# Kernel tuning notes

Hardware: AMD Instinct MI355X
Metric: run time of the kernel (lower is better)

Reference implementation:

```python
"""Hybrid decoder trunk: DEPTH layers with parallel head groups (Hymba-style).

Each layer: RMSNorm -> ONE combined input projection whose columns are split into
  [diff-attention q | k | v | RG-LRU x-branch | RG-LRU gate-branch]
  head group A: causal differential attention (4 heads, partial rotary on first 1/4 of head dims)
  head group B: Griffin recurrent block (width-4 causal depthwise conv -> RG-LRU scan, times GeLU gate)
  group outputs concatenated -> ONE output projection -> residual add.
Then RMSNorm -> squared-ReLU MLP -> residual add, then a Gemma-3n style per-layer
input embedding: sigmoid(gate(RMSNorm(h))) * (p[l] @ W) added to the residual.
Final RMSNorm.

Inputs: x (BATCH, SEQ, D_MODEL) f32, p (DEPTH, BATCH, SEQ, 256) f32,
positions (BATCH, SEQ) int32, stacked per-layer weights with leading DEPTH axis.
Output: (BATCH, SEQ, D_MODEL).
"""
import math
import jax, jax.numpy as jnp
from jax import lax

D_MODEL = 1024
BATCH = 16
SEQ = 2048
DEPTH = 4

ATTN_WIDTH = D_MODEL // 2
RNN_WIDTH = D_MODEL - ATTN_WIDTH
DIFF_HEAD_DIM = 64
N_DIFF_HEADS = ATTN_WIDTH // (2 * DIFF_HEAD_DIM)
V_HEAD_DIM = 2 * DIFF_HEAD_DIM
ROT_DIM = DIFF_HEAD_DIM // 4
ROPE_THETA = 500000.0
LRU_BLOCK = 64
N_LRU_BLOCKS = RNN_WIDTH // LRU_BLOCK
CONV_WIDTH = 4
LRU_C = 8.0
D_FF = 4 * D_MODEL
PLE_DIM = 256
Q_BLOCK = 128
EPS = 1e-6
IN_WIDTH = 3 * ATTN_WIDTH + 2 * RNN_WIDTH


def rms_norm(x, g):
    xf = x.astype(jnp.float32)
    y = xf * lax.rsqrt(jnp.mean(xf * xf, axis=-1, keepdims=True) + EPS)
    return (y * g.astype(jnp.float32)).astype(x.dtype)


def partial_rope(x, positions):
    half = ROT_DIM // 2
    inv_freq = ROPE_THETA ** (-jnp.arange(half, dtype=jnp.float32) * 2.0 / ROT_DIM)
    ang = positions.astype(jnp.float32)[..., None] * inv_freq
    cos = jnp.cos(ang)[:, :, None, None, :]
    sin = jnp.sin(ang)[:, :, None, None, :]
    xr = x[..., :ROT_DIM].astype(jnp.float32)
    x1, x2 = xr[..., :half], xr[..., half:]
    rot = jnp.concatenate([x1 * cos - x2 * sin, x2 * cos + x1 * sin], axis=-1)
    return jnp.concatenate([rot.astype(x.dtype), x[..., ROT_DIM:]], axis=-1)


def diff_attention(q, k, v, lam):
    B, S = q.shape[0], q.shape[1]
    nb = S // Q_BLOCK
    scale = DIFF_HEAD_DIM ** -0.5
    qb = q.reshape(B, nb, Q_BLOCK, N_DIFF_HEADS, 2, DIFF_HEAD_DIM).transpose(1, 0, 2, 3, 4, 5)
    q_idx = jnp.arange(S).reshape(nb, Q_BLOCK)
    k_idx = jnp.arange(S)

    def block(args):
        q_blk, qi = args
        s = jnp.einsum('bqhcd,bkhcd->bhcqk', q_blk, k).astype(jnp.float32) * scale
        mask = qi[:, None] >= k_idx[None, :]
        s = jnp.where(mask, s, -jnp.inf)
        pr = jax.nn.softmax(s, axis=-1)
        attn = pr[:, :, 0] - lam * pr[:, :, 1]
        return jnp.einsum('bhqk,bkhe->bqhe', attn.astype(v.dtype), v)

    out = lax.map(block, (qb, q_idx))
    return out.transpose(1, 0, 2, 3, 4).reshape(B, S, N_DIFF_HEADS, V_HEAD_DIM)


def causal_depthwise_conv(x, w, b):
    y = lax.conv_general_dilated(
        x, w[:, None, :].astype(x.dtype), window_strides=(1,),
        padding=[(CONV_WIDTH - 1, 0)],
        dimension_numbers=('NWC', 'WIO', 'NWC'),
        feature_group_count=x.shape[-1])
    return y + b


def rg_lru(x, w_a, b_a, w_x, b_x, lam_param):
    B, S, _ = x.shape
    xb = x.reshape(B, S, N_LRU_BLOCKS, LRU_BLOCK)
    r = jax.nn.sigmoid((jnp.einsum('bsgi,gij->bsgj', xb, w_a).reshape(B, S, RNN_WIDTH) + b_a).astype(jnp.float32))
    i = jax.nn.sigmoid((jnp.einsum('bsgi,gij->bsgj', xb, w_x).reshape(B, S, RNN_WIDTH) + b_x).astype(jnp.float32))
    log_a = -LRU_C * r * jax.nn.softplus(-lam_param.astype(jnp.float32))
    a = jnp.exp(log_a)
    b = jnp.sqrt(-jnp.expm1(2.0 * log_a)) * (i * x.astype(jnp.float32))

    def combine(left, right):
        a_l, b_l = left
        a_r, b_r = right
        return a_l * a_r, a_r * b_l + b_r

    _, h = lax.associative_scan(combine, (a, b), axis=1)
    return h.astype(x.dtype)


def setup_inputs(seed: int = 0) -> dict:
    key = jax.random.key(seed)
    ks = jax.random.split(key, 24)
    f32 = jnp.float32
    nrm = lambda k, shape, s: jax.random.normal(k, shape, f32) * s
    gain = lambda k, shape: 1.0 + 0.05 * jax.random.normal(k, shape, f32)
    a0 = jax.random.uniform(ks[15], (DEPTH, RNN_WIDTH), f32, 0.9, 0.999)
    s0 = a0 ** (1.0 / LRU_C)
    lru_lambda = jnp.log(s0) - jnp.log1p(-s0)
    positions = jnp.broadcast_to(jnp.arange(SEQ, dtype=jnp.int32)[None, :], (BATCH, SEQ))
    return {
        'x': nrm(ks[0], (BATCH, SEQ, D_MODEL), 1.0),
        'p': nrm(ks[1], (DEPTH, BATCH, SEQ, PLE_DIM), 1.0),
        'positions': positions,
        'w_in': nrm(ks[2], (DEPTH, D_MODEL, IN_WIDTH), D_MODEL ** -0.5),
        'w_out': nrm(ks[3], (DEPTH, D_MODEL, D_MODEL), D_MODEL ** -0.5),
        'g_mix': gain(ks[4], (DEPTH, D_MODEL)),
        'g_subln': gain(ks[5], (DEPTH, V_HEAD_DIM)),
        'lam_q': nrm(ks[6], (DEPTH, 2, DIFF_HEAD_DIM), 0.1),
        'lam_k': nrm(ks[7], (DEPTH, 2, DIFF_HEAD_DIM), 0.1),
        'conv_w': nrm(ks[8], (DEPTH, CONV_WIDTH, RNN_WIDTH), CONV_WIDTH ** -0.5),
        'conv_b': nrm(ks[9], (DEPTH, RNN_WIDTH), 0.01),
        'w_gate_a': nrm(ks[10], (DEPTH, N_LRU_BLOCKS, LRU_BLOCK, LRU_BLOCK), LRU_BLOCK ** -0.5),
        'b_gate_a': nrm(ks[11], (DEPTH, RNN_WIDTH), 0.01),
        'w_gate_x': nrm(ks[12], (DEPTH, N_LRU_BLOCKS, LRU_BLOCK, LRU_BLOCK), LRU_BLOCK ** -0.5),
        'b_gate_x': nrm(ks[13], (DEPTH, RNN_WIDTH), 0.01),
        'lru_lambda': lru_lambda,
        'g_mlp': gain(ks[14], (DEPTH, D_MODEL)),
        'w_mlp_in': nrm(ks[16], (DEPTH, D_MODEL, D_FF), D_MODEL ** -0.5),
        'w_mlp_out': nrm(ks[17], (DEPTH, D_FF, D_MODEL), D_FF ** -0.5),
        'g_ple': gain(ks[18], (DEPTH, D_MODEL)),
        'w_ple_gate': nrm(ks[19], (DEPTH, D_MODEL, D_MODEL), D_MODEL ** -0.5),
        'w_ple_proj': nrm(ks[20], (DEPTH, PLE_DIM, D_MODEL), PLE_DIM ** -0.5),
        'g_final': gain(ks[21], (D_MODEL,)),
    }


def reference(x, p, positions, w_in, w_out, g_mix, g_subln, lam_q, lam_k, conv_w, conv_b,
              w_gate_a, b_gate_a, w_gate_x, b_gate_x, lru_lambda, g_mlp, w_mlp_in, w_mlp_out,
              g_ple, w_ple_gate, w_ple_proj, g_final):
    B, S, _ = x.shape
    h = x
    A, R = ATTN_WIDTH, RNN_WIDTH
    for l in range(DEPTH):
        hn = rms_norm(h, g_mix[l])
        proj = hn @ w_in[l]
        q, k, v, xr, gr = jnp.split(proj, [A, 2 * A, 3 * A, 3 * A + R], axis=-1)
        q = partial_rope(q.reshape(B, S, N_DIFF_HEADS, 2, DIFF_HEAD_DIM), positions)
        k = partial_rope(k.reshape(B, S, N_DIFF_HEADS, 2, DIFF_HEAD_DIM), positions)
        v = v.reshape(B, S, N_DIFF_HEADS, V_HEAD_DIM)
        lam_init = 0.8 - 0.6 * math.exp(-0.3 * l)
        dots = jnp.sum(lam_q[l].astype(jnp.float32) * lam_k[l].astype(jnp.float32), axis=-1)
        lam = jnp.exp(dots[0]) - jnp.exp(dots[1]) + lam_init
        o = diff_attention(q, k, v, lam)
        o = (rms_norm(o, g_subln[l]) * (1.0 - lam_init)).reshape(B, S, A)
        xc = causal_depthwise_conv(xr, conv_w[l], conv_b[l])
        y = rg_lru(xc, w_gate_a[l], b_gate_a[l], w_gate_x[l], b_gate_x[l], lru_lambda[l])
        y = y * jax.nn.gelu(gr)
        h = h + jnp.concatenate([o, y], axis=-1) @ w_out[l]
        hm = rms_norm(h, g_mlp[l])
        h = h + jnp.square(jax.nn.relu(hm @ w_mlp_in[l])) @ w_mlp_out[l]
        gate = jax.nn.sigmoid(rms_norm(h, g_ple[l]) @ w_ple_gate[l])
        h = h + gate * (p[l] @ w_ple_proj[l])
    return rms_norm(h, g_final)
```

## Files before the change

### kernel.hip

```cpp
#include <hip/hip_runtime.h>
#include <cstdio>
#include <cstdint>
__device__ __forceinline__ int tid_opaque() { int t = threadIdx.x; asm volatile("" : "+v"(t)); return t; }
namespace pg8 {
#define PG8_LAS __attribute__((address_space(3)))
typedef unsigned short bf16_t;
typedef short bf16x8 __attribute__((ext_vector_type(8)));
typedef float f32x4 __attribute__((ext_vector_type(4)));
typedef unsigned u32x4 __attribute__((ext_vector_type(4)));
constexpr int BM = 256, BK = 64, HALF = 128, HTB = HALF * BK * 2  , STAGE_BYTES = 8 * HTB, NXCD = 8, WGM = 8;

__host__ __device__ __forceinline__ int lds_byte(int r, int c) { const int st = (r >> 4) * 2 + (c >> 5), rr = r & 15, cc = c & 31, ob = rr * 64 + cc * 2; return st * 1024 + (ob ^ (((ob >> 9) & 1) << 5)); }
__host__ __device__ __forceinline__ void stage_rc(int b, int& R, int& C) { const int st = b / 1024, sb = b % 1024, swz = sb ^ (((sb >> 9) & 1) << 5); R = (st >> 1) * 16 + swz / 64; C = (st & 1) * 32 + (swz % 64) / 2; }
__host__ __device__ __forceinline__ int perm32(int rho) { const int n = rho >> 4, i = rho & 15; return 8 * (i >> 2) + 4 * n + (i & 3); }

struct Unit { int pm, pn; };
struct Gemm { const bf16_t* A; const bf16_t* Bt; int M, N, K; };

struct StaticOrder {
    int nM, nN, nwg, G, c;
    __host__ __device__ void init(int M, int N, int G_, int c_) { nM = M / BM; nN = N / BM; nwg = nM * nN; G = G_; c = c_; }
    __host__ __device__ bool next(int i, Unit& u) const {
        const long L = (long)i * G + c; if (L >= nwg) return false;
        int wgid = (int)L; { const int q = nwg / NXCD, r = nwg % NXCD, xcd = wgid % NXCD, off = wgid / NXCD; wgid = (xcd < r ? xcd * (q + 1) : r * (q + 1) + (xcd - r) * q) + off; }
// ... 413 lines not shown
    VRD(1); SBAR(); GAPA(C0=__builtin_amdgcn_mfma_f32_32x32x16_bf16(kf[2],qr[1],C0,0,0,0),   P0[10],P0[11],P0[12],P0[13], pw1[0]=PKW(P0,8), pw1[1]=PKW(P0,10), pw1); \
    VRD(5); SBAR(); GAPA(C1=__builtin_amdgcn_mfma_f32_32x32x16_bf16(kf[3],qr[1],C1,0,0,0),   P0[14],P0[15],P1[0],P1[1],   pw1[2]=PKW(P0,12),pw1[3]=PKW(P0,14), pw1); \
    VRD(2); SBAR(); GAPA(C0=__builtin_amdgcn_mfma_f32_32x32x16_bf16(kf[4],qr[2],C0,0,0,0),   P1[2],P1[3],P1[4],P1[5],     pw2[0]=PKW(P1,0), pw2[1]=PKW(P1,2), pw2); \
    VRD(6); SBAR(); GAPA(C1=__builtin_amdgcn_mfma_f32_32x32x16_bf16(kf[5],qr[2],C1,0,0,0),   P1[6],P1[7],P1[8],P1[9],     pw2[2]=PKW(P1,4), pw2[3]=PKW(P1,6), pw2); \
    VRD(3); SBAR(); GAPA(C0=__builtin_amdgcn_mfma_f32_32x32x16_bf16(kf[6],qr[3],C0,0,0,0),   P1[10],P1[11],P1[12],P1[13], pw3[0]=PKW(P1,8), pw3[1]=PKW(P1,10), pw3); \
    VRD(7); SBAR(); GAPA(C1=__builtin_amdgcn_mfma_f32_32x32x16_bf16(kf[7],qr[3],C1,0,0,0),   P1[14],P1[15],0.f,0.f,       pw3[2]=PKW(P1,12),pw3[3]=PKW(P1,14), pw3); \
    l_reg+=sacc; \
    if(GK){DMA_K((t)+3,sl_cur);} if(GV){DMA_V((t)+1,sl_next);} \
    CMASK(C0,C1,t); \
    { float a=MX3(C0[0],C0[1],C1[0]),b=MX3(C0[2],C0[3],C1[1]); a=MX3(a,C1[2],C1[3]); \
      _Pragma("unroll") for(int r=4;r<16;r+=4){a=MX3(a,C0[r],C0[r+1]);b=MX3(b,C0[r+2],C0[r+3]);a=MX3(a,C1[r],C1[r+1]);b=MX3(b,C1[r+2],C1[r+3]);} \
      float rm=__builtin_fmaxf(a,b); { auto rr=__builtin_amdgcn_permlane32_swap(__float_as_uint(rm),__float_as_uint(rm),false,false); rm=__builtin_fmaxf(__uint_as_float(rr[0]),__uint_as_float(rr[1])); } \
      resc=false; \
      if(__builtin_expect(__any(rm>(float)THRL),0)){ const float dl=__builtin_fmaxf(rm,0.f); mhat+=dl; \
        _Pragma("unroll") for(int r=0;r<16;++r){C0[r]-=dl;C1[r]-=dl;} \
        _Pragma("unroll") for(int r=0;r<16;++r)negm[r]=-mhat; asm volatile("":"+v"(negm)); \
        const float f=__builtin_amdgcn_exp2f(-dl); l_reg*=f; if(hi==0)wsf[r32]=f; resc=true; } } \
    SBAR(); \
    GAPB(o[0]=__builtin_amdgcn_mfma_f32_32x32x16_bf16(PAF(0),VFR(0),o[0],0,0,0), C0,0); \
    GAPB(o[1]=__builtin_amdgcn_mfma_f32_32x32x16_bf16(PAF(0),VFR(4),o[1],0,0,0), C0,4); \
    KRD(GL,0); GAPB(o[0]=__builtin_amdgcn_mfma_f32_32x32x16_bf16(PAF(1),VFR(1),o[0],0,0,0), C0,8); \
    KRD(GL,1); GAPB(o[1]=__builtin_amdgcn_mfma_f32_32x32x16_bf16(PAF(1),VFR(5),o[1],0,0,0), C0,12); \
    KRD(GL,2); GAPB(o[0]=__builtin_amdgcn_mfma_f32_32x32x16_bf16(PAF(2),VFR(2),o[0],0,0,0), C1,0); \
    KRD(GL,3); GAPB(o[1]=__builtin_amdgcn_mfma_f32_32x32x16_bf16(PAF(2),VFR(6),o[1],0,0,0), C1,4); \
    GAPB(o[0]=__builtin_amdgcn_mfma_f32_32x32x16_bf16(PAF(3),VFR(3),o[0],0,0,0), C1,8); \
    GAPB(o[1]=__builtin_amdgcn_mfma_f32_32x32x16_bf16(PAF(3),VFR(7),o[1],0,0,0), C1,12); \
    }while(0)
  int t=1;
  #undef CMASK
  #define CMASK(P0,P1,t) do{}while(0)
  for(;t+5<NT;t+=2){
    STEP(pB0,pB1,pA0,pA1,t,true,true,true);     WAIT_BAR(2); RESC(); ROT();
    STEP(pA0,pA1,pB0,pB1,t+1,true,true,true);   WAIT_BAR(2); RESC(); ROT();
  }
  #undef CMASK
  #define CMASK(P0,P1,t) do{int jb_=(t)-(NT-4); if(jb_>=0)cmask(P0,P1,jb_,qrel,hi);}while(0)
  #define ENDW(tt) do{ if((tt)+3<NT){WAIT_BAR(2);} else if((tt)+2<NT){WAIT_BAR(1);} else {WAIT_BAR(0);} }while(0)
  for(;t+1<NT;t+=2){
    STEP(pB0,pB1,pA0,pA1,t,(t+3<NT),(t+1<NT),(t+1<NT));       ENDW(t);   RESC(); ROT();
    STEP(pA0,pA1,pB0,pB1,t+1,(t+4<NT),(t+2<NT),(t+2<NT));     ENDW(t+1); RESC(); ROT();
  }
  STEP(pB0,pB1,pA0,pA1,NT-1,false,false,false); RESC();
  { float sacc=pB0[0]+pB0[1]; _Pragma("unroll") for(int r=2;r<16;++r)sacc+=pB0[r]; _Pragma("unroll") for(int r=0;r<16;++r)sacc+=pB1[r]; l_reg+=sacc;
    pw0=(u32x4){PKW(pB0,0),PKW(pB0,2),PKW(pB0,4),PKW(pB0,6)};pw1=(u32x4){PKW(pB0,8),PKW(pB0,10),PKW(pB0,12),PKW(pB0,14)};pw2=(u32x4){PKW(pB1,0),PKW(pB1,2),PKW(pB1,4),PKW(pB1,6)};pw3=(u32x4){PKW(pB1,8),PKW(pB1,10),PKW(pB1,12),PKW(pB1,14)};
    SBAR(); pv(o,vb0+sl_cur,PAF(0),PAF(1),PAF(2),PAF(3)); }
  #undef PKW
  #undef PAF
  #undef VFR
  #undef PIN
  #undef MX3
  #undef GAPA
  #undef GAPB
  #undef EX
  #undef VRD
  #undef KRD
  #undef STEP
  #undef ENDW
  {auto rr=__builtin_amdgcn_permlane32_swap(__float_as_uint(l_reg),__float_as_uint(l_reg),false,false);l_reg=__uint_as_float(rr[0])+__uint_as_float(rr[1]);}
  if(hi==0)wsf[32+r32]=l_reg;asm volatile("s_waitcnt lgkmcnt(0)":::"memory");
  float rli[16];
  #pragma unroll
  for(int r=0;r<16;++r)rli[r]=__builtin_amdgcn_rcpf(wsf[32+crow(r,hi)]);
  bf16*Ow=Oh+(long)(q0+wid*QBLK)*PO;
  { bf16*stg=(bf16*)(shm+LDS_OST)+wid*2048;
    #pragma unroll
    for(int r=0;r<16;++r){const int orow=crow(r,hi);
      #pragma unroll
      for(int d0=0;d0<2;++d0)stg[orow*64+d0*32+r32]=__float2bfloat16(o[d0][r]*rli[r]);}
    asm volatile("s_waitcnt lgkmcnt(0)":::"memory");
    #pragma unroll
    for(int i=0;i<4;++i){const int row=i*8+(lane>>3),ch=lane&7; const u32x4 v=*(const u32x4*)(stg+row*64+ch*8); ATTN_STORE16(Ow+(long)row*PO+ch*8,v);} }
  asm volatile("s_waitcnt lgkmcnt(0)\n\ts_barrier":::"memory");
  #undef DMA_K
  #undef DMA_V
  #undef CMASK
  #undef START
  #undef RESC
  #undef ROT
}
constexpr int ATTN_LDS_BYTES=LDS_BYTES;
#undef SBAR
#undef WAIT_BAR
}
#include <hip/hip_cooperative_groups.h>
namespace cg = cooperative_groups;
constexpr int NWAVES = 8;
constexpr int BATCH = 16, SEQ = 2048, D = 1024, DEPTH = 4, FF = 4096, PLE = 256, INW = 2560, AW = 512, RW = 512;
constexpr int M = BATCH * SEQ;
constexpr size_t MiB = 1u << 20;
constexpr size_t WS_CS = 1 * MiB;
constexpr size_t WS_SSQ0 = 3 * MiB, WS_SSQ1 = 5 * MiB;
constexpr size_t WS_W = 8 * MiB, W_LAYER = 25 * MiB + 512 * 1024;
constexpr size_t WO_IN = 0, WO_OUT = 5 * MiB, WO_W1 = 7 * MiB, WO_W2 = 15 * MiB, WO_PG = 23 * MiB, WO_PP = 25 * MiB;
constexpr size_t WS_P16 = 110 * MiB;
constexpr size_t WS_XB0 = 126 * MiB;
constexpr size_t WS_R = 190 * MiB;
constexpr size_t WS_PROJ = WS_R;
constexpr size_t WS_OV = WS_R + 160 * MiB;
constexpr size_t WS_AO = WS_R + 224 * MiB;
constexpr size_t WS_HB = WS_R;
constexpr size_t WS_XBF = WS_R + 64 * MiB;
constexpr size_t WS_PP = WS_R;
constexpr size_t WS_END = WS_R + 288 * MiB;
static_assert(WS_W + DEPTH * W_LAYER <= WS_P16 && WS_P16 + (size_t)M * PLE * 2 <= WS_XB0 && WS_XB0 + (size_t)M * D * 2 <= WS_R && WS_HB + (size_t)M * FF * 2 <= WS_END, "d_ws map");
constexpr int RING_BYTES = 131072;
constexpr int LDS_BYTES = 147456;

#define GAS __attribute__((address_space(1)))
#define LAS __attribute__((address_space(3)))
typedef unsigned short bf16;
typedef unsigned v4u __attribute__((ext_vector_type(4)));
typedef float f32x4 __attribute__((ext_vector_type(4)));
typedef short bf16x8 __attribute__((ext_vector_type(8)));
#define LDS_WAIT() asm volatile("s_waitcnt lgkmcnt(0)" ::: "memory")
#define VM_WAIT() asm volatile("s_waitcnt vmcnt(0)" ::: "memory")
__device__ __forceinline__ unsigned f2bf(float f) { unsigned u = __builtin_bit_cast(unsigned, f); return (u + 0x7fffu + ((u >> 16) & 1u)) >> 16; }
__device__ __forceinline__ unsigned pk2(float lo, float hi) { unsigned r; asm("v_cvt_pk_bf16_f32 %0, %1, %2" : "=v"(r) : "v"(lo), "v"(hi)); return r; }
__device__ __forceinline__ float bf2f(unsigned short v) { return __uint_as_float((unsigned)v << 16); }
__device__ __forceinline__ float sigmoid_f(float x) { return __builtin_amdgcn_rcpf(1.f + __builtin_amdgcn_exp2f(-1.4426950408889634f * x)); }

typedef GAS unsigned gu32;
#define RLX_AGENT __ATOMIC_RELAXED, __HIP_MEMORY_SCOPE_AGENT
#define XB_TMO      128
#define XB_XCNT(j)  (256  + 64 * (j))
#define XB_XSUB(j)  (1280 + 64 * (j))
#define XB_XGEN(j)  (2304 + 64 * (j))
#define XB_TOP      3328
#define XB_TOPGEN   3392
#define XCD_BAR_WORDS 3456
#define XB_SPIN_CAP (1u << 18)

__device__ __forceinline__ unsigned xb_ld(unsigned* p)              { return __hip_atomic_load(p, __ATOMIC_RELAXED, __HIP_MEMORY_SCOPE_AGENT); }
__device__ __forceinline__ unsigned xb_add(unsigned* p, unsigned v) { return __hip_atomic_fetch_add(p, v, __ATOMIC_RELAXED, __HIP_MEMORY_SCOPE_AGENT); }
__device__ __forceinline__ unsigned xb_xcc_id() { return (unsigned)__builtin_amdgcn_s_getreg((3 << 11) | 20) & 0xFu; }
#define XB_SPIN(cond, bar) do { unsigned _sp = 0; while (cond) { __builtin_amdgcn_s_sleep(1); \
    if ((++_sp & 255u) == 0u) { if (xb_ld(&(bar)[XB_TMO])) break; if (_sp > XB_SPIN_CAP) { atomicAdd(&(bar)[XB_TMO], 1u); break; } } } } while (0)

struct XcdBarrier {
    unsigned* bar; unsigned x;
    volatile LAS unsigned* st;
};

__device__ __forceinline__ XcdBarrier xcd_barrier_post(unsigned* bar, volatile LAS unsigned* st) {
    XcdBarrier b; b.bar = bar; b.x = xb_xcc_id(); b.st = st;
    if (threadIdx.x == 0) (void)xb_add(&bar[XB_XCNT(b.x)], 1u);
    return b;
}
__device__ __forceinline__ void xcd_barrier_complete(unsigned* bar, unsigned x, unsigned& nloc, unsigned& nx) {
    const unsigned G = gridDim.x * gridDim.y * gridDim.z;
    unsigned sum, cnt, mine, sp = 0u;
    for (;;) {
        sum = 0u; cnt = 0u; mine = 0u;
#pragma unroll
        for (unsigned j = 0; j < 16; ++j) { const unsigned c = xb_ld(&bar[XB_XCNT(j)]); sum += c; cnt += (c > 0u) ? 1u : 0u; mine = (j == x) ? c : mine; }
        if (sum == G) break;
        __builtin_amdgcn_s_sleep(1);
        if ((++sp & 255u) == 0u) { if (xb_ld(&bar[XB_TMO])) break; if (sp > XB_SPIN_CAP) { atomicAdd(&bar[XB_TMO], 1u); break; } }
    }
    nloc = mine > 0u ? mine : 1u; nx = cnt > 0u ? cnt : 1u;
}

__device__ __forceinline__ void xcd_barrier(const XcdBarrier& b) {
    asm volatile("s_waitcnt vmcnt(0)" ::: "memory");
    __syncthreads();
    if (threadIdx.x == 0) {
        unsigned* bar = b.bar;
        __builtin_amdgcn_s_waitcnt(0);
        unsigned nloc = b.st[0], nx = b.st[1];
        if (nloc == 0u) { xcd_barrier_complete(bar, b.x, nloc, nx); b.st[0] = nloc; b.st[1] = nx; }
        const unsigned old = xb_add(&bar[XB_XSUB(b.x)], 1u);
        const unsigned gen = old / nloc;
        if (old + 1u == (gen + 1u) * nloc) {
            __builtin_amdgcn_fence(__ATOMIC_RELEASE, "agent");
            asm volatile("s_waitcnt vmcnt(0)" ::: "memory");
            const unsigned og = xb_add(&bar[XB_TOP], 1u);
            const unsigned tg = og / nx;
            if (og + 1u == (tg + 1u) * nx) xb_add(&bar[XB_TOPGEN], 1u);
            else XB_SPIN(xb_ld(&bar[XB_TOPGEN]) == tg, bar);
            __builtin_amdgcn_fence(__ATOMIC_ACQUIRE, "agent");
            xb_add(&bar[XB_XGEN(b.x)], 1u);
            asm volatile("s_waitcnt vmcnt(0)" ::: "memory");
        } else {
            XB_SPIN(xb_ld(&bar[XB_XGEN(b.x)]) == gen, bar);
            __builtin_amdgcn_fence(__ATOMIC_ACQUIRE, "agent");
            asm volatile("s_waitcnt vmcnt(0)" ::: "memory");
        }
    }
    __syncthreads();
}

struct Frame {
    LAS unsigned char* lds;
    LAS const unsigned long long* tab;
};
struct Who { int tid, lane, wave, vcu, G; };
__device__ __forceinline__ Who who() { Who w; w.tid = tid_opaque(); w.lane = w.tid & 63; w.wave = __builtin_amdgcn_readfirstlane(w.tid >> 6);
    int bx = blockIdx.x, G = gridDim.x; asm volatile("" : "+s"(bx), "+s"(G)); w.G = G; w.vcu = (G % 8 == 0) ? (bx % 8) * (G / 8) + bx / 8 : bx; return w; }
__device__ __forceinline__ int opaque_s(int v) { asm volatile("" : "+s"(v)); return v; }
__device__ __forceinline__ const void* ptab(LAS const unsigned long long* tab, int k) {
    const unsigned long long v = tab[k]; const unsigned lo = __builtin_amdgcn_readfirstlane((unsigned)v), hi = __builtin_amdgcn_readfirstlane((unsigned)(v >> 32));
    return (const void*)(((unsigned long long)hi << 32) | lo);
}
#define FIN(k) ((const float*)ptab(F.tab, (k)))
#define FOUT() ((float*)ptab(F.tab, 23))
#define FWS(off) ((unsigned char*)ptab(F.tab, 24) + (off))
enum { I_X = 0, I_P, I_POS, I_WIN, I_WOUT, I_GMIX, I_GSUBLN, I_LAMQ, I_LAMK, I_CONVW, I_CONVB, I_WGA, I_BGA, I_WGX, I_BGX, I_LRULAM, I_GMLP, I_WMLPIN, I_WMLPOUT, I_GPLE, I_WPLEGATE, I_WPLEPROJ, I_GFINAL };

__device__ __forceinline__ float wave_sum(float v) {
#pragma unroll
    for (int o = 1; o < 64; o <<= 1) v += __shfl_xor(v, o);
    return v;
}
__device__ __forceinline__ void p0_transpose_item(const float* W, const float* gain, int K, int N, bf16* WT, LAS float* scr, int item, int lane) {
    const int nblk = N / 32, kb = item / nblk, nb = item % nblk, k0 = 64 * kb, n0 = 32 * nb;
    const int c = lane & 7;
    float v[32];
#pragma unroll
    for (int i = 0; i < 32; ++i) v[i] = W[(size_t)(k0 + 2 * i + (lane >> 5)) * N + n0 + (lane & 31)];
    f32x4 ga = {1.f, 1.f, 1.f, 1.f}, gb = ga;
    if (gain) { ga = *(const f32x4*)(gain + k0 + 8 * c); gb = *(const f32x4*)(gain + k0 + 8 * c + 4); }
#pragma unroll
    for (int i = 0; i < 32; ++i) scr[(2 * i + (lane >> 5)) * 33 + (lane & 31)] = v[i];
    LDS_WAIT(); asm volatile("" ::: "memory");
#pragma unroll
    for (int j = 0; j < 4; ++j) { const int n = (lane >> 3) + 8 * j; const LAS float* s = scr + (8 * c) * 33 + n;
        v4u o; o.x = pk2(s[0 * 33] * ga.x, s[1 * 33] * ga.y); o.y = pk2(s[2 * 33] * ga.z, s[3 * 33] * ga.w); o.z = pk2(s[4 * 33] * gb.x, s[5 * 33] * gb.y); o.w = pk2(s[6 * 33] * gb.z, s[7 * 33] * gb.w);
        *(GAS v4u*)(WT + (size_t)(n0 + n) * K + k0 + 8 * c) = o; }
    LDS_WAIT(); asm volatile("" ::: "memory");
}
__device__ __forceinline__ void p0_prologue(Frame& F) {
    const Who W = who();
    LAS float* scr = (LAS float*)(F.lds + W.wave * 16384);
    const int gw = W.vcu * NWAVES + W.wave, NGW = W.G * NWAVES;
    unsigned char* ws = FWS(0);
    const float *w_in = FIN(I_WIN), *w_out = FIN(I_WOUT), *w_mlp_in = FIN(I_WMLPIN), *w_mlp_out = FIN(I_WMLPOUT), *w_ple_gate = FIN(I_WPLEGATE), *w_ple_proj = FIN(I_WPLEPROJ), *g_mix = FIN(I_GMIX), *g_mlp = FIN(I_GMLP), *g_ple = FIN(I_GPLE);
    constexpr int I_IN = (D / 64) * (INW / 32), I_OUT = (D / 64) * (D / 32), I_1 = (D / 64) * (FF / 32), I_2 = (FF / 64) * (D / 32), I_PG = I_OUT, I_PP = (PLE / 64) * (D / 32);
    constexpr int PER_L = I_IN + I_OUT + I_1 + I_2 + I_PG + I_PP;
    for (int it = gw; it < DEPTH * PER_L; it += NGW) {
        const int l = it / PER_L; int r = it % PER_L; bf16* wl = (bf16*)(ws + WS_W + (size_t)l * W_LAYER);
        if (r < I_IN) { p0_transpose_item(w_in + (size_t)l * D * INW, g_mix + l * D, D, INW, (bf16*)((unsigned char*)wl + WO_IN), scr, r, W.lane); continue; } r -= I_IN;
        if (r < I_OUT) { p0_transpose_item(w_out + (size_t)l * D * D, nullptr, D, D, (bf16*)((unsigned char*)wl + WO_OUT), scr, r, W.lane); continue; } r -= I_OUT;
        if (r < I_1) { p0_transpose_item(w_mlp_in + (size_t)l * D * FF, g_mlp + l * D, D, FF, (bf16*)((unsigned char*)wl + WO_W1), scr, r, W.lane); continue; } r -= I_1;
        if (r < I_2) { p0_transpose_item(w_mlp_out + (size_t)l * FF * D, nullptr, FF, D, (bf16*)((unsigned char*)wl + WO_W2), scr, r, W.lane); continue; } r -= I_2;
        if (r < I_PG) { p0_transpose_item(w_ple_gate + (size_t)l * D * D, g_ple + l * D, D, D, (bf16*)((unsigned char*)wl + WO_PG), scr, r, W.lane); continue; } r -= I_PG;
        p0_transpose_item(w_ple_proj + (size_t)l * PLE * D, nullptr, PLE, D, (bf16*)((unsigned char*)wl + WO_PP), scr, r, W.lane);
    }
    const float* x_ = FIN(I_X); bf16* XB1_ = (bf16*)FOUT(); float* SSQ1_ = (float*)(ws + WS_SSQ1); float* CS_ = (float*)(ws + WS_CS); const int* pos_ = (const int*)FIN(I_POS);
#pragma unroll 4
    for (int m = gw; m < M; m += NGW) {
        const GAS f32x4* xr = (const GAS f32x4*)(x_ + (size_t)m * D) + W.lane;
        GAS unsigned long long* o8 = (GAS unsigned long long*)(XB1_ + (size_t)m * D) + W.lane; float s = 0.f;
#pragma unroll
        for (int j = 0; j < 4; ++j) { const f32x4 v = xr[64 * j]; s += (v.x * v.x + v.y * v.y) + (v.z * v.z + v.w * v.w);
            o8[64 * j] = (unsigned long long)pk2(v.x, v.y) | ((unsigned long long)pk2(v.z, v.w) << 32); }
        s = wave_sum(s);
        if (W.lane < 16) SSQ1_[(size_t)m * 16 + W.lane] = (W.lane == 0) ? s : 0.f;
    }
}
__device__ __forceinline__ void convert_p(Frame& F, int l) {
    const Who W = who();
    const float* src = FIN(I_P) + (size_t)l * M * PLE; bf16* P16_ = (bf16*)FWS(WS_P16);
#pragma unroll 4
    for (size_t e = (size_t)W.vcu * NWAVES * 64 + W.tid; e < (size_t)M * PLE / 8; e += (size_t)W.G * NWAVES * 64) {
        const f32x4 a = *(const GAS f32x4*)(src + e * 8), b = *(const GAS f32x4*)(src + e * 8 + 4);
        v4u o; o.x = pk2(a.x, a.y); o.y = pk2(a.z, a.w); o.z = pk2(b.x, b.y); o.w = pk2(b.z, b.w);
        *(GAS v4u*)(P16_ + e * 8) = o; }
}
__device__ __forceinline__ void final_norm(Frame& F) {
    const Who W = who();
    const int gw = W.vcu * NWAVES + W.wave, NGW = W.G * NWAVES;
    const float* SSQ1_ = (const float*)FWS(WS_SSQ1); float* O_ = FOUT(); const float* gf_ = FIN(I_GFINAL); const bf16* XBF_ = (const bf16*)FWS(WS_XBF);
#pragma unroll 4
    for (int m = gw; m < M; m += NGW) {
        const float rs = pg8::row_rs(SSQ1_, m);
        const GAS unsigned long long* hr = (const GAS unsigned long long*)(XBF_ + (size_t)m * D) + W.lane; GAS f32x4* orow = (GAS f32x4*)(O_ + (size_t)m * D) + W.lane; const GAS f32x4* gr = (const GAS f32x4*)gf_ + W.lane;
#pragma unroll
        for (int j = 0; j < 4; ++j) { const unsigned long long w8 = hr[64 * j]; const unsigned lo = (unsigned)w8, hi = (unsigned)(w8 >> 32); const f32x4 g = gr[64 * j];
            const f32x4 v = {pg8::bf_lo(lo), pg8::bf_hi(lo), pg8::bf_lo(hi), pg8::bf_hi(hi)}; orow[64 * j] = v * rs * g; }
    }
}

__device__ __forceinline__ void lru_item(Frame& F, int l, int item) {
    const int b = item >> 4, g = (item >> 1) & 7, hf = item & 1;
    const int tid_ = tid_opaque(), lane = tid_ & 63, w = __builtin_amdgcn_readfirstlane(tid_ >> 6), r = lane & 15, q = lane >> 4;
// ... 103 lines not shown
                const float A0 = __shfl(Al, r), A1 = __shfl(Al, r + 16), A2 = __shfl(Al, r + 32);
                const float H0 = __shfl(Hl, r), H1 = __shfl(Hl, r + 16), H2 = __shfl(Hl, r + 32), H3 = __shfl(Hl, r + 48), A3 = __shfl(Al, r + 48);
                const float c0 = hrun[n], c1 = A0 * c0 + H0, c2 = A1 * c1 + H1, c3 = A2 * c2 + H2, c4 = A3 * c3 + H3;
                hrun[n] = c4;
                float h = (q == 0) ? c0 : (q == 1) ? c1 : (q == 2) ? c2 : c3;
#pragma unroll
                for (int i = 0; i < 4; ++i) { h = a[i] * h + bb[i]; const float gv = bf2f(gq[n][i]);
                    const float ge = gv * sigmoid_f(1.5957691216057308f * (gv + 0.044715f * gv * gv * gv));
                    ycol[(size_t)(ts + 4 * q + i) * D + 16 * n] = (bf16)(pk2(h * ge, 0.f) & 0xffffu); }
            }
            cur[0] = nxt[0]; cur[1] = nxt[1];
        }
    }
    __syncthreads();
}

__device__ __forceinline__ void attn_post(Frame& F, int l, int b, int h, int qb, float lam, float oscale) {
    const int tid_ = tid_opaque(), lane = tid_ & 63, wave_ = __builtin_amdgcn_readfirstlane(tid_ >> 6), rsub = lane >> 4, e8 = (lane & 15) * 8;
    const float* gs = FIN(I_GSUBLN) + l * 128 + e8; const bf16* OV_ = (const bf16*)FWS(WS_OV); bf16* AO_ = (bf16*)FWS(WS_AO); const f32x4 g0 = *(const f32x4*)gs, g1 = *(const f32x4*)(gs + 4);
    const size_t rowbase = (size_t)b * SEQ + qb * 256 + wave_ * 32;
#pragma unroll 4
    for (int it = 0; it < 8; ++it) { const size_t row = rowbase + it * 4 + rsub;
        const v4u a = *(const GAS v4u*)(OV_ + row * D + h * 256 + e8), c = *(const GAS v4u*)(OV_ + row * D + h * 256 + 128 + e8);
        f32x4 d0 = {pg8::bf_lo(a.x) - lam * pg8::bf_lo(c.x), pg8::bf_hi(a.x) - lam * pg8::bf_hi(c.x), pg8::bf_lo(a.y) - lam * pg8::bf_lo(c.y), pg8::bf_hi(a.y) - lam * pg8::bf_hi(c.y)};
        f32x4 d1 = {pg8::bf_lo(a.z) - lam * pg8::bf_lo(c.z), pg8::bf_hi(a.z) - lam * pg8::bf_hi(c.z), pg8::bf_lo(a.w) - lam * pg8::bf_lo(c.w), pg8::bf_hi(a.w) - lam * pg8::bf_hi(c.w)};
        float ss = pg8::sumsq8(d0, d1);
        ss += __shfl_xor(ss, 1); ss += __shfl_xor(ss, 2); ss += __shfl_xor(ss, 4); ss += __shfl_xor(ss, 8);
        const float rs = __builtin_amdgcn_rsqf(ss * (1.f / 128.f) + 1e-6f) * oscale;
        d0 = d0 * rs * g0; d1 = d1 * rs * g1;
        v4u o; o.x = pk2(d0.x, d0.y); o.y = pk2(d0.z, d0.w); o.z = pk2(d1.x, d1.y); o.w = pk2(d1.z, d1.w);
        *(GAS v4u*)(AO_ + row * D + h * 128 + e8) = o; }
}

struct Args { const void* in[23]; float* out; unsigned char* ws; int ph_lo, ph_hi; };
constexpr int N_PHASES = 2 + 6 * DEPTH;
__global__ void __launch_bounds__(NWAVES * 64, 2) hymba_fwd(Args args) {
    extern __shared__ __attribute__((aligned(16))) unsigned char lds[];
    cg::grid_group grid = cg::this_grid();
    Frame F;
    F.lds = (LAS unsigned char*)lds;
    { LAS unsigned long long* tabw = (LAS unsigned long long*)(F.lds + RING_BYTES + 1024);
      if (threadIdx.x == 0) {
#pragma unroll
          for (int k = 0; k < 23; ++k) tabw[k] = (unsigned long long)args.in[k];
          tabw[23] = (unsigned long long)args.out; tabw[24] = (unsigned long long)args.ws; }
      F.tab = tabw; }
    __syncthreads();
    const int lo = args.ph_lo, hi = args.ph_hi;
#define IN(k) (lo <= (k) && (k) < hi)
#define SEAM(k) do { if (IN(k) && IN((k) + 1)) xcd_barrier(bar); } while (0)

    if (blockIdx.x == 0) { unsigned* bw = (unsigned*)args.ws; for (int u = threadIdx.x; u < XCD_BAR_WORDS; u += NWAVES * 64) bw[u] = 0u; }
    if (threadIdx.x < 2) ((volatile LAS unsigned*)(F.lds + RING_BYTES + 2048))[threadIdx.x] = 0u;
    if (IN(0)) { p0_prologue(F); }
    grid.sync();
    XcdBarrier bar = xcd_barrier_post((unsigned*)args.ws, (volatile LAS unsigned*)(F.lds + RING_BYTES + 2048));

#pragma unroll 1
    for (int l_ = 0; l_ < DEPTH; ++l_) {
        const int pb = 1 + 6 * l_;
        if (IN(pb + 0)) {
            const Who W = who(); const int l = opaque_s(l_);
            unsigned char* ws = FWS(0); const unsigned char* wl = ws + WS_W + (size_t)l * W_LAYER;
            pg8::Gemm g{(const bf16*)FOUT(), (const bf16*)(wl + WO_IN), M, INW, D}; pg8::StaticOrder S; S.init(M, INW, W.G, opaque_s((int)blockIdx.x));
            pg8::EpiIn E{(bf16*)(ws + WS_PROJ), INW, (const float*)(ws + WS_SSQ1), (const int*)FIN(I_POS), attn_body::C2};
            pg8::gemm_phase<pg8::EpiIn, pg8::StaticOrder, true, true>(F.lds, g, S, E);
        }
        SEAM(pb + 0);
        if (IN(pb + 1)) {
            const Who W = who(); const int l = opaque_s(l_);
            float lam, oscale;
            { const float* lq = FIN(I_LAMQ) + l * 128; const float* lk = FIN(I_LAMK) + l * 128;
              const float d0 = wave_sum(lq[W.lane] * lk[W.lane]), d1 = wave_sum(lq[64 + W.lane] * lk[64 + W.lane]);
              const float li = 0.8f - 0.6f * __expf(-0.3f * (float)l); lam = __expf(d0) - __expf(d1) + li; oscale = 1.f - li; }
#if defined(PROBE_ATTN2)
            for (int rep_ = 0; rep_ < 2; ++rep_)
#endif
            for (int item = W.vcu; item < 256; item += W.G) {
                const int bh = item >> 2, s = item & 3, b = bh >> 2, h = bh & 3;
                const attn_body::bf16* pj = (const attn_body::bf16*)((const bf16*)FWS(WS_PROJ) + (size_t)b * SEQ * INW); attn_body::bf16* ov = (attn_body::bf16*)((bf16*)FWS(WS_OV) + (size_t)b * SEQ * D);
#pragma unroll 1
                for (int k = 0; k < 2; ++k) { const int qb = k ? 7 - s : s;
#pragma unroll 1
                    for (int j = 0; j < 4; ++j) { const int c = j >> 1, vh = j & 1;
                        attn_body::attn_unit<8>(qb, pj + (h * 2 + c) * 64, pj + AW + (h * 2 + c) * 64, pj + 2 * AW + h * 128 + vh * 64, ov + h * 256 + c * 128 + vh * 64, (char*)lds); }
                    VM_WAIT(); __syncthreads(); __builtin_amdgcn_fence(__ATOMIC_ACQUIRE, "agent"); VM_WAIT();
                    attn_post(F, l, b, h, qb, lam, oscale);
                }
            }
            __syncthreads();
#if defined(PROBE_LRU2)
            for (int rep_ = 0; rep_ < 2; ++rep_)
#endif
            for (int item = W.vcu; item < 256; item += W.G) lru_item(F, l, item);
        }
        SEAM(pb + 1);
        if (IN(pb + 2)) {
            const Who W = who(); const int l = opaque_s(l_);
            unsigned char* ws = FWS(0); const unsigned char* wl = ws + WS_W + (size_t)l * W_LAYER;
            pg8::Gemm g{(const bf16*)(ws + WS_AO), (const bf16*)(wl + WO_OUT), M, D, D}; pg8::StaticOrder S; S.init(M, D, W.G, opaque_s((int)blockIdx.x));
            pg8::EpiRes E{(const bf16*)FOUT(), (bf16*)(ws + WS_XB0), (float*)(ws + WS_SSQ0)};
            pg8::gemm_phase<pg8::EpiRes, pg8::StaticOrder, true, true>(F.lds, g, S, E);
        }
        SEAM(pb + 2);
        if (IN(pb + 3)) {
            const Who W = who(); const int l = opaque_s(l_);
            convert_p(F, l);
            unsigned char* ws = FWS(0); const unsigned char* wl = ws + WS_W + (size_t)l * W_LAYER;
            pg8::Gemm g{(const bf16*)(ws + WS_XB0), (const bf16*)(wl + WO_W1), M, FF, D}; pg8::StaticOrder S; S.init(M, FF, W.G, opaque_s((int)blockIdx.x));
            pg8::EpiMlpIn E{(bf16*)(ws + WS_HB), FF, (const float*)(ws + WS_SSQ0)};
            pg8::gemm_phase<pg8::EpiMlpIn, pg8::StaticOrder, true, true>(F.lds, g, S, E);
        }
        SEAM(pb + 3);
        if (IN(pb + 4)) {
            const Who W = who(); const int l = opaque_s(l_);
            unsigned char* ws = FWS(0); const unsigned char* wl = ws + WS_W + (size_t)l * W_LAYER;
            pg8::Gemm g{(const bf16*)(ws + WS_HB), (const bf16*)(wl + WO_W2), M, D, FF}; pg8::StaticOrder S; S.init(M, D, W.G, opaque_s((int)blockIdx.x));
            pg8::EpiRes E{(const bf16*)(ws + WS_XB0), (bf16*)(ws + WS_XB0), (float*)(ws + WS_SSQ0)};
            pg8::gemm_phase<pg8::EpiRes, pg8::StaticOrder, true, true>(F.lds, g, S, E);
        }
        SEAM(pb + 4);
        if (IN(pb + 5)) {
            const Who W = who(); const int l = opaque_s(l_);
            { unsigned char* ws = FWS(0); const unsigned char* wl = ws + WS_W + (size_t)l * W_LAYER;
              pg8::Gemm g{(const bf16*)(ws + WS_P16), (const bf16*)(wl + WO_PP), M, D, opaque_s(PLE)}; pg8::StaticOrder S; S.init(M, D, W.G, opaque_s((int)blockIdx.x));
              pg8::EpiPlain E{(bf16*)(ws + WS_PP), D};
              pg8::gemm_phase<pg8::EpiPlain, pg8::StaticOrder, true, true>(F.lds, g, S, E); }
            VM_WAIT(); __syncthreads();
            { unsigned char* ws = FWS(0); const unsigned char* wl = ws + WS_W + (size_t)l * W_LAYER;
              pg8::Gemm g{(const bf16*)(ws + WS_XB0), (const bf16*)(wl + WO_PG), M, D, D}; pg8::StaticOrder S; S.init(M, D, W.G, opaque_s((int)blockIdx.x));
              pg8::EpiPle E{(const bf16*)(ws + WS_XB0), (l == DEPTH - 1) ? (bf16*)(ws + WS_XBF) : (bf16*)FOUT(), (const float*)(ws + WS_SSQ0), (float*)(ws + WS_SSQ1), (const bf16*)(ws + WS_PP)};
              pg8::gemm_phase<pg8::EpiPle, pg8::StaticOrder, true, true>(F.lds, g, S, E); }
        }
        SEAM(pb + 5);
    }
    if (IN(N_PHASES - 1)) final_norm(F);
#undef IN
#undef SEAM
}

extern "C" void kernel_launch(void* const* d_in, const int* in_sizes, int n_in, void* d_out, int out_size, void* d_ws, size_t ws_size, hipStream_t stream) {
    static int grid = 0;
    if (grid == 0) {
        if (n_in != 23 || in_sizes[0] != M * D || out_size != M * D || ws_size < WS_END) { fprintf(stderr, "kernel_launch: unexpected shapes: n_in %d in0 %d out %d ws %zu (need %zu); nothing launched\n", n_in, n_in > 0 ? in_sizes[0] : -1, out_size, ws_size, (size_t)WS_END); grid = -1; return; }
        int dev = 0, cus = 0, per_cu = 0;
        if (hipGetDevice(&dev) != hipSuccess || hipDeviceGetAttribute(&cus, hipDeviceAttributeMultiprocessorCount, dev) != hipSuccess) { grid = -1; return; }
        if (hipFuncSetAttribute((const void*)hymba_fwd, hipFuncAttributeMaxDynamicSharedMemorySize, LDS_BYTES) != hipSuccess) { fprintf(stderr, "kernel_launch: hipFuncSetAttribute failed\n"); grid = -1; return; }
        if (hipOccupancyMaxActiveBlocksPerMultiprocessor(&per_cu, (const void*)hymba_fwd, NWAVES * 64, LDS_BYTES) != hipSuccess || per_cu < 1) { fprintf(stderr, "kernel_launch: occupancy query reports %d\n", per_cu); per_cu = 1; }
        (void)hipGetLastError();
        grid = cus * per_cu;
    }
    if (grid < 0) return;
    Args a{};
    for (int i = 0; i < 23; ++i) a.in[i] = d_in[i];
    a.out = (float*)d_out; a.ws = (unsigned char*)d_ws;
#ifndef MK_CUTS
    a.ph_lo = 0; a.ph_hi = N_PHASES;
    void* kargs[] = {&a};
    hipError_t e = hipLaunchCooperativeKernel((const void*)hymba_fwd, dim3(grid), dim3(NWAVES * 64), kargs, LDS_BYTES, stream);
    if (e != hipSuccess) fprintf(stderr, "kernel_launch: cooperative launch failed: %s (grid %d)\n", hipGetErrorString(e), grid);
#else
    for (int ph = 0; ph < N_PHASES; ++ph) { a.ph_lo = ph; a.ph_hi = ph + 1; void* kargs[] = {&a};
        hipError_t e = hipLaunchCooperativeKernel((const void*)hymba_fwd, dim3(grid), dim3(NWAVES * 64), kargs, LDS_BYTES, stream);
        if (e != hipSuccess) { fprintf(stderr, "kernel_launch: launch %d failed: %s\n", ph, hipGetErrorString(e)); break; } }
#endif
}
```

Measured before the change: 5.327 ms.

## Compute full 128-wide V head per attention unit instead of two 64-wide halves

Adds an attention unit that processes the full 128-dim V head in one pass, so QK^T scores, softmax and K loads are computed once per (component, q-block) rather than twice for each V half. The PV product now accumulates four 32-column output tiles, with V staged in larger LDS slots and output written in two halves through the Q staging buffer. This removes the redundant QK^T and exp work and K traffic, at the cost of more accumulator registers and LDS, which may lower occupancy. The pointer table helper is also changed to go through a global address-space cast.

```diff
diff --git a/kernel.hip b/kernel.hip
--- a/kernel.hip
+++ b/kernel.hip
@@ -519,6 +519,187 @@
 #undef SBAR
 #undef WAIT_BAR
 }
+namespace attn2 {
+using namespace attn_body;
+constexpr int KSLOT=8192, VSLOT=16384;
+constexpr int L_K=0, L_V=3*KSLOT, L_WS=L_V+3*VSLOT, L_Q=L_WS+NW*64*4, L_END=L_Q+NW*4096;
+#define SBAR() __builtin_amdgcn_sched_barrier(0)
+#define WAIT_BAR(N) asm volatile("s_waitcnt vmcnt(" #N ") lgkmcnt(0)\n\ts_barrier":::"memory")
+__device__ __forceinline__ void pv4(f32x16*o,int vb,bf16x8 pa0,bf16x8 pa1,bf16x8 pa2,bf16x8 pa3){
+  #pragma unroll
+  for(int d0=0;d0<4;++d0){s16x4 lo[4],hi[4];
+    #pragma unroll
+    for(int ks=0;ks<4;++ks){
+      asm volatile("ds_read_b64_tr_b16 %0,%1 offset:%c2":"=&v"(lo[ks]):"v"(vb),"i"(d0*4096+ks*1024):"memory");
+      asm volatile("ds_read_b64_tr_b16 %0,%1 offset:%c2":"=&v"(hi[ks]):"v"(vb),"i"(d0*4096+ks*1024+512):"memory");}
+    asm volatile("s_waitcnt lgkmcnt(0)":::"memory");SBAR();
+    #define PK(k) (bf16x8){lo[k][0],lo[k][1],lo[k][2],lo[k][3],hi[k][0],hi[k][1],hi[k][2],hi[k][3]}
+    o[d0]=__builtin_amdgcn_mfma_f32_32x32x16_bf16(pa0,PK(0),o[d0],0,0,0);
+    o[d0]=__builtin_amdgcn_mfma_f32_32x32x16_bf16(pa1,PK(1),o[d0],0,0,0);
+    o[d0]=__builtin_amdgcn_mfma_f32_32x32x16_bf16(pa2,PK(2),o[d0],0,0,0);
+    o[d0]=__builtin_amdgcn_mfma_f32_32x32x16_bf16(pa3,PK(3),o[d0],0,0,0);
+    #undef PK
+  }
+}
+template<int THRL> __device__ __forceinline__ void attn_unit128(int qb,const bf16*Qh,const bf16*__restrict__ Kh,const bf16*__restrict__ Vh,bf16*Oh,char*shm){
+  const int tid=tid_opaque(),lane=tid&63,r32=lane&31,hi=lane>>5; const int wid=__builtin_amdgcn_readfirstlane(tid>>6);
+  const int q0=qb*QB;
+  const bf16*Qw=Qh+(long)(q0+wid*QBLK)*PQ;
+  const unsigned lds0=(unsigned)(uintptr_t)shm;
+  float*wsf=(float*)(shm+L_WS)+wid*64;
+  const bf16*ksrc=Kh+(long)lane*PQ+wid*8;
+  const bf16*vsrc=Vh+(long)(16*(wid&3)+(lane>>2))*PQ+(wid>>2)*32+(lane&3)*8;
+  const unsigned kdst=lds0+L_K+wid*1024, vdst=lds0+L_V+wid*1024, qdst=lds0+L_Q+wid*4096;
+  #define DMA_K(t,slot) glds16(ksrc+(long)(t)*KVBLK*PQ,(unsigned)__builtin_amdgcn_readfirstlane(kdst+(slot)))
+  #define DMA_V(t,slot) do{ glds16(vsrc+(long)(t)*KVBLK*PQ,(unsigned)__builtin_amdgcn_readfirstlane(vdst+2*(slot))); glds16(vsrc+(long)(t)*KVBLK*PQ+64,(unsigned)__builtin_amdgcn_readfirstlane(vdst+2*(slot)+8192)); }while(0)
+  const int vb0=(int)(lds0+L_V)+((lane>>4)&1)*32+(lane&3)*8+(4*hi+((lane&15)>>2))*64;
+  const char*Kbase=shm+L_K; bf16x8 kf[8];
+  const lds_cptr shm3=(lds_cptr)shm; const lds_cptr kp0=shm3+L_K+hi*1024+r32*16; const lds_cptr vp0=shm3+L_V+((lane>>4)&1)*32+(lane&3)*8+(4*hi+((lane&15)>>2))*64;
+  const lds_cptr qp=shm3+L_Q+wid*4096+lane*16;
+  #define QLD(d) (*(const __attribute__((address_space(3))) bf16x8*)(qp+(d)*1024))
+  const int NT=(q0+QB)/KVBLK;
+  DMA_K(0,0);DMA_V(0,0);DMA_K(1,KSLOT);
+  #pragma unroll
+  for(int d0=0;d0<4;++d0)glds16(&Qw[(long)r32*PQ+d0*16+hi*8],(unsigned)__builtin_amdgcn_readfirstlane(qdst+d0*1024));
+  float mhat=0.f,l_reg=0.f;f32x16 o[4];o[0]=f32x16{};o[1]=f32x16{};o[2]=f32x16{};o[3]=f32x16{};
+  const f32x16 zero16=f32x16{};
+  const int qrel=wid*QBLK+r32;
+  #define CMASK(P0,P1,t) do{int jb_=(t)-(NT-4); if(jb_>=0)cmask(P0,P1,jb_,qrel,hi);}while(0)
+  bool resc=false;
+  #define START(P0,P1) do{ const float rm=rowmax(P0,P1); resc=false; \
+    { const float dl=rm; mhat=fadd_s(mhat,dl); \
+      _Pragma("unroll") for(int r=0;r<16;++r){P0[r]=fsub_s(P0[r],dl);P1[r]=fsub_s(P1[r],dl);} } \
+    _Pragma("unroll") for(int r=0;r<16;++r)P0[r]=__builtin_amdgcn_exp2f(P0[r]); }while(0)
+  #define RESC() do{ if(resc){ asm volatile("s_waitcnt lgkmcnt(0)":::"memory"); \
+      _Pragma("unroll") for(int d_=0;d_<4;++d_) _Pragma("unroll") for(int r=0;r<16;++r)o[d_][r]*=wsf[crow(r,hi)]; } }while(0)
+  f32x16 pA0,pA1,pB0,pB1;
+  int sl_prev=0,sl_cur=0,sl_next=KSLOT;
+  #define ROT() do{sl_prev=sl_cur;sl_cur=sl_next;sl_next=(sl_next==(NSLOT-1)*KSLOT)?0:sl_next+KSLOT;}while(0)
+  DMA_K(2,2*KSLOT);
+  WAIT_BAR(1);
+  { bf16x8 q4[4];
+    #pragma unroll
+    for(int d0=0;d0<4;++d0)q4[d0]=QLD(d0);
+    qkt(pA0,pA1,Kbase,q4,zero16,r32,hi); }
+  asm volatile("s_nop 15\n\ts_nop 7":"+v"(pA0),"+v"(pA1));CMASK(pA0,pA1,0);
+  START(pA0,pA1);
+  _Pragma("unroll") for(int r=0;r<16;++r)pA1[r]=__builtin_amdgcn_exp2f(pA1[r]);
+  WAIT_BAR(0);
+  DMA_K(3,0);DMA_V(1,KSLOT);
+  ROT();
+  kload8(kf,kp0+sl_cur);
+  WAIT_BAR(3);
+  s16x4 vlo[16],vhi[16]; u32x4 pw0,pw1,pw2,pw3;
+  #define PKW(P,B) cvtpk_s(P[B],P[B+1])
+  #define PAF(k) __builtin_bit_cast(bf16x8,pw##k)
+  #define VFR(i) (bf16x8){vlo[i][0],vlo[i][1],vlo[i][2],vlo[i][3],vhi[i][0],vhi[i][1],vhi[i][2],vhi[i][3]}
+  #define PIN(x) asm volatile("":"+v"(x))
+  #define MX3(a,b,c) __builtin_fmaxf(__builtin_fmaxf((a),(b)),(c))
+  #define GAPA(MF,A0,A1,A2,A3,W0,W1,PW) do{ MF; sacc+=A0; sacc+=A1; sacc+=A2; sacc+=A3; PIN(sacc); W0; W1; PIN(PW); SBAR(); }while(0)
+  #define EX(v) __builtin_amdgcn_exp2f((v)-mhat)
+  #define GAPB(MF,X,B) do{ MF; X[B]=EX(X[B]); X[B+1]=EX(X[B+1]); PIN(X); SBAR(); }while(0)
+  #define VRD(i) do{ vlo[i]=vtr(vp_+(((i)>>2)*4096+((i)&3)*1024)); vhi[i]=vtr(vp_+(((i)>>2)*4096+((i)&3)*1024+512)); }while(0)
+  #define KRD(G,j) do{ if(G){ kload2(kf,kp0+sl_next,j); SBAR(); } }while(0)
+  #define PVM(d,ks) o[d]=__builtin_amdgcn_mfma_f32_32x32x16_bf16(PAF(ks),VFR((d)*4+(ks)),o[d],0,0,0)
+  #define STEP(C0,C1,P0,P1,t,GK,GV,GL) do{ SBAR(); \
+    const lds_cptr vp_=vp0+2*sl_prev; \
+    const bf16x8 q0_=QLD(0),q1_=QLD(1),q2_=QLD(2),q3_=QLD(3); \
+    VRD(0); SBAR(); float sacc=(P0[0]+P0[1]); \
+    GAPA(C0=__builtin_amdgcn_mfma_f32_32x32x16_bf16(kf[0],q0_,zero16,0,0,0), P0[2],P0[3],P0[4],P0[5],     pw0[0]=PKW(P0,0), pw0[1]=PKW(P0,2), pw0); \
+    VRD(4); SBAR(); GAPA(C1=__builtin_amdgcn_mfma_f32_32x32x16_bf16(kf[1],q0_,zero16,0,0,0), P0[6],P0[7],P0[8],P0[9],     pw0[2]=PKW(P0,4), pw0[3]=PKW(P0,6), pw0); \
+    VRD(8); SBAR(); GAPA(C0=__builtin_amdgcn_mfma_f32_32x32x16_bf16(kf[2],q1_,C0,0,0,0),   P0[10],P0[11],P0[12],P0[13], pw1[0]=PKW(P0,8), pw1[1]=PKW(P0,10), pw1); \
+    VRD(12); SBAR(); GAPA(C1=__builtin_amdgcn_mfma_f32_32x32x16_bf16(kf[3],q1_,C1,0,0,0),   P0[14],P0[15],P1[0],P1[1],   pw1[2]=PKW(P0,12),pw1[3]=PKW(P0,14), pw1); \
+    VRD(1); SBAR(); GAPA(C0=__builtin_amdgcn_mfma_f32_32x32x16_bf16(kf[4],q2_,C0,0,0,0),   P1[2],P1[3],P1[4],P1[5],     pw2[0]=PKW(P1,0), pw2[1]=PKW(P1,2), pw2); \
+    VRD(5); SBAR(); GAPA(C1=__builtin_amdgcn_mfma_f32_32x32x16_bf16(kf[5],q2_,C1,0,0,0),   P1[6],P1[7],P1[8],P1[9],     pw2[2]=PKW(P1,4), pw2[3]=PKW(P1,6), pw2); \
+    VRD(9); SBAR(); GAPA(C0=__builtin_amdgcn_mfma_f32_32x32x16_bf16(kf[6],q3_,C0,0,0,0),   P1[10],P1[11],P1[12],P1[13], pw3[0]=PKW(P1,8), pw3[1]=PKW(P1,10), pw3); \
+    VRD(13); SBAR(); GAPA(C1=__builtin_amdgcn_mfma_f32_32x32x16_bf16(kf[7],q3_,C1,0,0,0),   P1[14],P1[15],0.f,0.f,       pw3[2]=PKW(P1,12),pw3[3]=PKW(P1,14), pw3); \
+    l_reg+=sacc; \
+    if(GK){DMA_K((t)+3,sl_cur);} if(GV){DMA_V((t)+1,sl_next);} \
+    CMASK(C0,C1,t); \
+    { float a=MX3(C0[0],C0[1],C1[0]),b=MX3(C0[2],C0[3],C1[1]); a=MX3(a,C1[2],C1[3]); \
+      _Pragma("unroll") for(int r=4;r<16;r+=4){a=MX3(a,C0[r],C0[r+1]);b=MX3(b,C0[r+2],C0[r+3]);a=MX3(a,C1[r],C1[r+1]);b=MX3(b,C1[r+2],C1[r+3]);} \
+      float rm=__builtin_fmaxf(a,b); { auto rr=__builtin_amdgcn_permlane32_swap(__float_as_uint(rm),__float_as_uint(rm),false,false); rm=__builtin_fmaxf(__uint_as_float(rr[0]),__uint_as_float(rr[1])); } \
+      rm-=mhat; resc=false; \
+      if(__builtin_expect(__any(rm>(float)THRL),0)){ const float dl=__builtin_fmaxf(rm,0.f); mhat+=dl; \
+        const float f=__builtin_amdgcn_exp2f(-dl); l_reg*=f; if(hi==0)wsf[r32]=f; resc=true; } } \
+    SBAR(); \
+    GAPB(PVM(0,0), C0,0);  VRD(2);  SBAR(); \
+    GAPB(PVM(1,0), C0,2);  VRD(6);  SBAR(); \
+    GAPB(PVM(2,0), C0,4);  VRD(10); SBAR(); \
+    GAPB(PVM(3,0), C0,6);  VRD(14); SBAR(); \
+    GAPB(PVM(0,1), C0,8);  VRD(3);  SBAR(); \
+    GAPB(PVM(1,1), C0,10); VRD(7);  SBAR(); \
+    GAPB(PVM(2,1), C0,12); VRD(11); SBAR(); \
+    GAPB(PVM(3,1), C0,14); VRD(15); SBAR(); \
+    KRD(GL,0); GAPB(PVM(0,2), C1,0); \
+    GAPB(PVM(1,2), C1,2); \
+    KRD(GL,1); GAPB(PVM(2,2), C1,4); \
+    GAPB(PVM(3,2), C1,6); \
+    KRD(GL,2); GAPB(PVM(0,3), C1,8); \
+    GAPB(PVM(1,3), C1,10); \
+    KRD(GL,3); GAPB(PVM(2,3), C1,12); \
+    GAPB(PVM(3,3), C1,14); \
+    }while(0)
+  int t=1;
+  #undef CMASK
+  #define CMASK(P0,P1,t) do{}while(0)
+  for(;t+5<NT;t+=2){
+    STEP(pB0,pB1,pA0,pA1,t,true,true,true);     WAIT_BAR(3); RESC(); ROT();
+    STEP(pA0,pA1,pB0,pB1,t+1,true,true,true);   WAIT_BAR(3); RESC(); ROT();
+  }
+  #undef CMASK
+  #define CMASK(P0,P1,t) do{int jb_=(t)-(NT-4); if(jb_>=0)cmask(P0,P1,jb_,qrel,hi);}while(0)
+  #define ENDW(tt) do{ if((tt)+3<NT){WAIT_BAR(3);} else if((tt)+2<NT){WAIT_BAR(2);} else {WAIT_BAR(0);} }while(0)
+  for(;t+1<NT;t+=2){
+    STEP(pB0,pB1,pA0,pA1,t,(t+3<NT),(t+1<NT),(t+1<NT));       ENDW(t);   RESC(); ROT();
+    STEP(pA0,pA1,pB0,pB1,t+1,(t+4<NT),(t+2<NT),(t+2<NT));     ENDW(t+1); RESC(); ROT();
+  }
+  STEP(pB0,pB1,pA0,pA1,NT-1,false,false,false); RESC();
+  { float sacc=pB0[0]+pB0[1]; _Pragma("unroll") for(int r=2;r<16;++r)sacc+=pB0[r]; _Pragma("unroll") for(int r=0;r<16;++r)sacc+=pB1[r]; l_reg+=sacc;
+    pw0=(u32x4){PKW(pB0,0),PKW(pB0,2),PKW(pB0,4),PKW(pB0,6)};pw1=(u32x4){PKW(pB0,8),PKW(pB0,10),PKW(pB0,12),PKW(pB0,14)};pw2=(u32x4){PKW(pB1,0),PKW(pB1,2),PKW(pB1,4),PKW(pB1,6)};pw3=(u32x4){PKW(pB1,8),PKW(pB1,10),PKW(pB1,12),PKW(pB1,14)};
+    SBAR(); pv4(o,vb0+2*sl_cur,PAF(0),PAF(1),PAF(2),PAF(3)); }
+  #undef PKW
+  #undef PAF
+  #undef VFR
+  #undef PIN
+  #undef MX3
+  #undef GAPA
+  #undef GAPB
+  #undef EX
+  #undef VRD
+  #undef KRD
+  #undef PVM
+  #undef STEP
+  #undef ENDW
+  {auto rr=__builtin_amdgcn_permlane32_swap(__float_as_uint(l_reg),__float_as_uint(l_reg),false,false);l_reg=__uint_as_float(rr[0])+__uint_as_float(rr[1]);}
+  if(hi==0)wsf[32+r32]=l_reg;asm volatile("s_waitcnt lgkmcnt(0)":::"memory");
+  float rli[16];
+  #pragma unroll
+  for(int r=0;r<16;++r)rli[r]=__builtin_amdgcn_rcpf(wsf[32+crow(r,hi)]);
+  bf16*Ow=Oh+(long)(q0+wid*QBLK)*PO;
+  { bf16*stg=(bf16*)(shm+L_Q)+wid*2048;
+    #pragma unroll
+    for(int hf=0;hf<2;++hf){
+      #pragma unroll
+      for(int r=0;r<16;++r){const int orow=crow(r,hi);
+        #pragma unroll
+        for(int d0=0;d0<2;++d0)stg[orow*64+d0*32+r32]=__float2bfloat16(o[2*hf+d0][r]*rli[r]);}
+      asm volatile("s_waitcnt lgkmcnt(0)":::"memory");
+      #pragma unroll
+      for(int i=0;i<4;++i){const int row=i*8+(lane>>3),ch=lane&7; const u32x4 v=*(const u32x4*)(stg+row*64+ch*8); ATTN_STORE16(Ow+(long)row*PO+hf*64+ch*8,v);}
+      asm volatile("s_waitcnt lgkmcnt(0)":::"memory"); } }
+  asm volatile("s_waitcnt lgkmcnt(0)\n\ts_barrier":::"memory");
+  #undef DMA_K
+  #undef DMA_V
+  #undef QLD
+  #undef CMASK
+  #undef START
+  #undef RESC
+  #undef ROT
+}
+#undef SBAR
+#undef WAIT_BAR
+}
 #include <hip/hip_cooperative_groups.h>
 namespace cg = cooperative_groups;
 constexpr int NWAVES = 8;
@@ -636,7 +817,8 @@
 __device__ __forceinline__ int opaque_s(int v) { asm volatile("" : "+s"(v)); return v; }
 __device__ __forceinline__ const void* ptab(LAS const unsigned long long* tab, int k) {
     const unsigned long long v = tab[k]; const unsigned lo = __builtin_amdgcn_readfirstlane((unsigned)v), hi = __builtin_amdgcn_readfirstlane((unsigned)(v >> 32));
-    return (const void*)(((unsigned long long)hi << 32) | lo);
+    GAS const char* g = (GAS const char*)(((unsigned long long)hi << 32) | lo);
+    return (const void*)g;
 }
 #define FIN(k) ((const float*)ptab(F.tab, (k)))
 #define FOUT() ((float*)ptab(F.tab, 23))
@@ -906,8 +1088,8 @@
 #pragma unroll 1
                 for (int k = 0; k < 2; ++k) { const int qb = k ? 7 - s : s;
 #pragma unroll 1
-                    for (int j = 0; j < 4; ++j) { const int c = j >> 1, vh = j & 1;
-                        attn_body::attn_unit<8>(qb, pj + (h * 2 + c) * 64, pj + AW + (h * 2 + c) * 64, pj + 2 * AW + h * 128 + vh * 64, ov + h * 256 + c * 128 + vh * 64, (char*)lds); }
+                    for (int c = 0; c < 2; ++c)
+                        attn2::attn_unit128<8>(qb, pj + (h * 2 + c) * 64, pj + AW + (h * 2 + c) * 64, pj + 2 * AW + h * 128, ov + h * 256 + c * 128, (char*)lds);
                     VM_WAIT(); __syncthreads(); __builtin_amdgcn_fence(__ATOMIC_ACQUIRE, "agent"); VM_WAIT();
                     attn_post(F, l, b, h, qb, lam, oscale);
                 }
```

After: 4.996 ms. -6.2%, faster.
